# Kernel tuning notes

Measured on AMD Instinct MI355X. Metric: run time of the kernel, lower is better.

The kernel has to match this reference:

```python
import math
import jax, jax.numpy as jnp
from jax import lax
import numpy as np

D_MODEL = 2048
BATCH = 4
SEQ = 4096
DEPTH = 2

HEAD_DIM = 128
SB_HEADS = D_MODEL // 256
DIFF_HEADS = D_MODEL // 512
DIFF_V_DIM = 2 * HEAD_DIM
SB_WIDTH = SB_HEADS * HEAD_DIM
DIFF_QK_WIDTH = DIFF_HEADS * 2 * HEAD_DIM
DIFF_V_WIDTH = DIFF_HEADS * DIFF_V_DIM
EVEN_IN_WIDTH = 3 * SB_WIDTH + 2 * DIFF_QK_WIDTH + DIFF_V_WIDTH
EVEN_MIX_WIDTH = SB_WIDTH + DIFF_V_WIDTH

MLA_HEADS = D_MODEL // 128
MLA_Q_RANK = 512
MLA_KV_RANK = 512
MLA_NOPE_DIM = 128
MLA_ROPE_DIM = 64
MLA_V_DIM = 128
MLA_QK_DIM = MLA_NOPE_DIM + MLA_ROPE_DIM
MLA_IN_WIDTH = MLA_Q_RANK + MLA_KV_RANK + MLA_ROPE_DIM

FFN_DIM = -(-8 * D_MODEL // (3 * 256)) * 256
ROPE_THETA = 10000.0
Q_BLOCK = 128
LN_EPS = 1e-5
RMS_EPS = 1e-6
DN_ALPHA = (2 * DEPTH) ** 0.25
DN_BETA = (8 * DEPTH) ** -0.25
N_EVEN = (DEPTH + 1) // 2
N_ODD = DEPTH // 2


def layer_norm(x, g, b):
    xf = x.astype(jnp.float32)
    mu = jnp.mean(xf, axis=-1, keepdims=True)
    var = jnp.mean(jnp.square(xf - mu), axis=-1, keepdims=True)
    y = (xf - mu) * lax.rsqrt(var + LN_EPS) * g.astype(jnp.float32) + b.astype(jnp.float32)
    return y.astype(x.dtype)


def rms_norm(x, g, eps):
    xf = x.astype(jnp.float32)
    y = xf * lax.rsqrt(jnp.mean(jnp.square(xf), axis=-1, keepdims=True) + eps)
    return (y * g.astype(jnp.float32)).astype(x.dtype)


def rope_tables(positions, dim):
    inv_freq = ROPE_THETA ** (-jnp.arange(0, dim, 2, dtype=jnp.float32) / dim)
    ang = positions.astype(jnp.float32)[..., None] * inv_freq
    return jnp.cos(ang)[:, :, None, :], jnp.sin(ang)[:, :, None, :]


def apply_rope(x, cos, sin):
    x1, x2 = jnp.split(x.astype(jnp.float32), 2, axis=-1)
    return jnp.concatenate([x1 * cos - x2 * sin, x2 * cos + x1 * sin], axis=-1).astype(x.dtype)


def to_blocks(q):
    *lead, s, d = q.shape
    return jnp.moveaxis(q.reshape(*lead, s // Q_BLOCK, Q_BLOCK, d), -3, 0)


def from_blocks(o):
    o = jnp.moveaxis(o, 0, -3)
    *lead, nb, qb, d = o.shape
    return o.reshape(*lead, nb * qb, d)


def block_positions(i, seq_len):
    q_pos = i * Q_BLOCK + jnp.arange(Q_BLOCK)
    k_pos = jnp.arange(seq_len)
    return q_pos[:, None], k_pos[None, :]


def stick_breaking_attention(q, k, v):
    seq_len, d = q.shape[-2], q.shape[-1]
    scale = d ** -0.5

    def one_block(args):
        i, q_i = args
        qp, kp = block_positions(i, seq_len)
        strict = kp < qp
        z = jnp.einsum('bhqd,bhkd->bhqk', q_i, k).astype(jnp.float32) * scale
        log_beta = jax.nn.log_sigmoid(z)
        log_one_minus = jnp.where(strict, jax.nn.log_sigmoid(-z), 0.0)
        later = lax.cumsum(log_one_minus, axis=3, reverse=True) - log_one_minus
        w = jnp.where(strict, jnp.exp(log_beta + later), 0.0)
        return jnp.einsum('bhqk,bhkd->bhqd', w.astype(v.dtype), v)

    nb = seq_len // Q_BLOCK
    out = lax.map(one_block, (jnp.arange(nb), to_blocks(q)))
    return from_blocks(out)


def differential_attention(q, k, v, lam):
    seq_len, d = q.shape[-2], q.shape[-1]
    scale = d ** -0.5

    def one_block(args):
        i, q_i = args
        qp, kp = block_positions(i, seq_len)
        causal = kp <= qp
        s = jnp.einsum('bhmqd,bhmkd->bhmqk', q_i, k).astype(jnp.float32) * scale
        p = jax.nn.softmax(jnp.where(causal, s, -jnp.inf), axis=-1)
        a = p[:, :, 0] - lam * p[:, :, 1]
        return jnp.einsum('bhqk,bhkd->bhqd', a.astype(v.dtype), v)

    nb = seq_len // Q_BLOCK
    q_b = jnp.moveaxis(to_blocks(q), 0, 0)
    out = lax.map(one_block, (jnp.arange(nb), q_b))
    return from_blocks(out)


def causal_softmax_attention(q, k, v, scale):
    seq_len = q.shape[-2]

    def one_block(args):
        i, q_i = args
        qp, kp = block_positions(i, seq_len)
        s = jnp.einsum('bhqd,bhkd->bhqk', q_i, k).astype(jnp.float32) * scale
        p = jax.nn.softmax(jnp.where(kp <= qp, s, -jnp.inf), axis=-1)
        return jnp.einsum('bhqk,bhkd->bhqd', p.astype(v.dtype), v)

    nb = seq_len // Q_BLOCK
    out = lax.map(one_block, (jnp.arange(nb), to_blocks(q)))
    return from_blocks(out)


def sb_diff_mixer(x, cos_full, sin_full, w_in, w_out, lq1, lk1, lq2, lk2, subln_g, lambda_init):
    b, s, _ = x.shape
    h = x @ w_in
    cuts = list(np.cumsum([SB_WIDTH, SB_WIDTH, SB_WIDTH, DIFF_QK_WIDTH, DIFF_QK_WIDTH]))
    qa, ka, va, qd, kd, vd = jnp.split(h, cuts, axis=-1)

    def heads(t, n, d):
        return t.reshape(b, s, n, d).transpose(0, 2, 1, 3)

    oa = stick_breaking_attention(heads(qa, SB_HEADS, HEAD_DIM),
                                  heads(ka, SB_HEADS, HEAD_DIM),
                                  heads(va, SB_HEADS, HEAD_DIM))
    oa = oa.transpose(0, 2, 1, 3).reshape(b, s, SB_WIDTH)

    def diff_qk(t):
        t = apply_rope(t.reshape(b, s, 2 * DIFF_HEADS, HEAD_DIM), cos_full, sin_full)
        return t.reshape(b, s, DIFF_HEADS, 2, HEAD_DIM).transpose(0, 2, 3, 1, 4)

    lam = (jnp.exp(jnp.sum(lq1.astype(jnp.float32) * lk1.astype(jnp.float32)))
           - jnp.exp(jnp.sum(lq2.astype(jnp.float32) * lk2.astype(jnp.float32)))
           + lambda_init)
    od = differential_attention(diff_qk(qd), diff_qk(kd), heads(vd, DIFF_HEADS, DIFF_V_DIM), lam)
    od = rms_norm(od, subln_g, LN_EPS) * (1.0 - lambda_init)
    od = od.transpose(0, 2, 1, 3).reshape(b, s, DIFF_V_WIDTH)

    return jnp.concatenate([oa, od.astype(oa.dtype)], axis=-1) @ w_out


def mla_mixer(x, cos_rope, sin_rope, w_in, q_norm_g, kv_norm_g, w_q_up, w_kv_up, w_out):
    b, s, _ = x.shape
    h = x @ w_in
    c_q, c_kv, k_pe = jnp.split(h, [MLA_Q_RANK, MLA_Q_RANK + MLA_KV_RANK], axis=-1)
    q = (rms_norm(c_q, q_norm_g, RMS_EPS) @ w_q_up).reshape(b, s, MLA_HEADS, MLA_QK_DIM)
    q_nope, q_pe = jnp.split(q, [MLA_NOPE_DIM], axis=-1)
    q_pe = apply_rope(q_pe, cos_rope, sin_rope)
    kv = (rms_norm(c_kv, kv_norm_g, RMS_EPS) @ w_kv_up).reshape(b, s, MLA_HEADS, MLA_NOPE_DIM + MLA_V_DIM)
    k_nope, v = jnp.split(kv, [MLA_NOPE_DIM], axis=-1)
    k_pe = apply_rope(k_pe[:, :, None, :], cos_rope, sin_rope)
    k_pe = jnp.broadcast_to(k_pe, (b, s, MLA_HEADS, MLA_ROPE_DIM))
    qh = jnp.concatenate([q_nope, q_pe], axis=-1).transpose(0, 2, 1, 3)
    kh = jnp.concatenate([k_nope, k_pe], axis=-1).transpose(0, 2, 1, 3)
    o = causal_softmax_attention(qh, kh, v.transpose(0, 2, 1, 3), MLA_QK_DIM ** -0.5)
    return o.transpose(0, 2, 1, 3).reshape(b, s, MLA_HEADS * MLA_V_DIM) @ w_out


def swiglu_ffn(x, w_gate, w_up, w_down):
    return (jax.nn.silu(x @ w_gate) * (x @ w_up)) @ w_down


def setup_inputs(seed: int = 0) -> dict:
    key = jax.random.key(seed)
    ks = jax.random.split(key, 24)

    def w(k, shape, fan_in, gain=1.0):
        return jax.random.normal(k, shape, jnp.float32) * (gain * fan_in ** -0.5)

    def near_one(k, shape):
        return 1.0 + 0.02 * jax.random.normal(k, shape, jnp.float32)

    offsets = jax.random.randint(ks[1], (BATCH, 1), 0, 4096, dtype=jnp.int32)
    positions = (offsets + jnp.arange(SEQ, dtype=jnp.int32)[None, :]).astype(jnp.int32)

    return {
        "x": jax.random.normal(ks[0], (BATCH, SEQ, D_MODEL), jnp.float32),
        "positions": positions,
        "sb_diff_w_in": w(ks[2], (N_EVEN, D_MODEL, EVEN_IN_WIDTH), D_MODEL),
        "sb_diff_w_out": w(ks[3], (N_EVEN, EVEN_MIX_WIDTH, D_MODEL), EVEN_MIX_WIDTH, DN_BETA),
        "diff_lambda_q1": 0.1 * jax.random.normal(ks[4], (N_EVEN, HEAD_DIM), jnp.float32),
        "diff_lambda_k1": 0.1 * jax.random.normal(ks[5], (N_EVEN, HEAD_DIM), jnp.float32),
        "diff_lambda_q2": 0.1 * jax.random.normal(ks[6], (N_EVEN, HEAD_DIM), jnp.float32),
        "diff_lambda_k2": 0.1 * jax.random.normal(ks[7], (N_EVEN, HEAD_DIM), jnp.float32),
        "diff_subln_g": near_one(ks[8], (N_EVEN, DIFF_V_DIM)),
        "mla_w_in": w(ks[9], (N_ODD, D_MODEL, MLA_IN_WIDTH), D_MODEL),
        "mla_q_norm_g": near_one(ks[10], (N_ODD, MLA_Q_RANK)),
        "mla_kv_norm_g": near_one(ks[11], (N_ODD, MLA_KV_RANK)),
        "mla_w_q_up": w(ks[12], (N_ODD, MLA_Q_RANK, MLA_HEADS * MLA_QK_DIM), MLA_Q_RANK),
        "mla_w_kv_up": w(ks[13], (N_ODD, MLA_KV_RANK, MLA_HEADS * (MLA_NOPE_DIM + MLA_V_DIM)), MLA_KV_RANK),
        "mla_w_out": w(ks[14], (N_ODD, MLA_HEADS * MLA_V_DIM, D_MODEL), MLA_HEADS * MLA_V_DIM, DN_BETA),
        "ffn_w_gate": w(ks[15], (DEPTH, D_MODEL, FFN_DIM), D_MODEL),
        "ffn_w_up": w(ks[16], (DEPTH, D_MODEL, FFN_DIM), D_MODEL),
        "ffn_w_down": w(ks[17], (DEPTH, FFN_DIM, D_MODEL), FFN_DIM, DN_BETA),
        "ln_g": near_one(ks[18], (DEPTH, 2, D_MODEL)),
        "ln_b": 0.02 * jax.random.normal(ks[19], (DEPTH, 2, D_MODEL), jnp.float32),
    }


def reference(x, positions, sb_diff_w_in, sb_diff_w_out, diff_lambda_q1, diff_lambda_k1,
              diff_lambda_q2, diff_lambda_k2, diff_subln_g, mla_w_in, mla_q_norm_g,
              mla_kv_norm_g, mla_w_q_up, mla_w_kv_up, mla_w_out, ffn_w_gate, ffn_w_up,
              ffn_w_down, ln_g, ln_b):
    cos_full, sin_full = rope_tables(positions, HEAD_DIM)
    cos_rope, sin_rope = rope_tables(positions, MLA_ROPE_DIM)
    for layer in range(DEPTH):
        if layer % 2 == 0:
            i = layer // 2
            lambda_init = 0.8 - 0.6 * math.exp(-0.3 * layer)
            mix = sb_diff_mixer(x, cos_full, sin_full, sb_diff_w_in[i], sb_diff_w_out[i],
                                diff_lambda_q1[i], diff_lambda_k1[i], diff_lambda_q2[i],
                                diff_lambda_k2[i], diff_subln_g[i], lambda_init)
        else:
            j = layer // 2
            mix = mla_mixer(x, cos_rope, sin_rope, mla_w_in[j], mla_q_norm_g[j], mla_kv_norm_g[j],
                            mla_w_q_up[j], mla_w_kv_up[j], mla_w_out[j])
        x = layer_norm(DN_ALPHA * x + mix, ln_g[layer, 0], ln_b[layer, 0])
        x = layer_norm(DN_ALPHA * x + swiglu_ffn(x, ffn_w_gate[layer], ffn_w_up[layer], ffn_w_down[layer]),
                       ln_g[layer, 1], ln_b[layer, 1])
    return x
```

## Files before the change

kernel.hip:

```cpp
#include <hip/hip_runtime.h>
#include <hip/hip_cooperative_groups.h>
#include <cstdio>
#include <cstdint>
namespace cg = cooperative_groups;
namespace pg8 {
#define PG8_LAS __attribute__((address_space(3)))
typedef unsigned short bf16_t;
typedef short bf16x8 __attribute__((ext_vector_type(8)));
typedef float f32x4 __attribute__((ext_vector_type(4)));
typedef unsigned u32x4 __attribute__((ext_vector_type(4)));
constexpr int BM = 256, BK = 64, HALF = 128, HTB = HALF * BK * 2  , STAGE_BYTES = 8 * HTB, NXCD = 8, WGM = 4;

__host__ __device__ __forceinline__ int lds_byte(int r, int c) { const int st = (r >> 4) * 2 + (c >> 5), rr = r & 15, cc = c & 31, ob = rr * 64 + cc * 2; return st * 1024 + (ob ^ (((ob >> 9) & 1) << 5)); }
__host__ __device__ __forceinline__ void stage_rc(int b, int& R, int& C) { const int st = b / 1024, sb = b % 1024, swz = sb ^ (((sb >> 9) & 1) << 5); R = (st >> 1) * 16 + swz / 64; C = (st & 1) * 32 + (swz % 64) / 2; }
__host__ __device__ __forceinline__ int perm32(int rho) { const int n = rho >> 4, i = rho & 15; return 8 * (i >> 2) + 4 * n + (i & 3); }

struct Unit { int pm, pn; };
struct Gemm { const bf16_t* A; const bf16_t* Bt; int M, N, K; };

struct StaticOrder {
    int nM, nN, nwg, G, c, wgm;
    __host__ __device__ void init(int M, int N, int G_, int c_, int wgm_ = 4) { nM = M / BM; nN = N / BM; nwg = nM * nN; G = G_; c = c_; wgm = wgm_; }
    __host__ __device__ bool next(int i, Unit& u) const {
        const long L = (long)i * G + c; if (L >= nwg) return false;
        int wgid = (int)L; { const int q = nwg / NXCD, r = nwg % NXCD, xcd = wgid % NXCD, off = wgid / NXCD; wgid = (xcd < r ? xcd * (q + 1) : r * (q + 1) + (xcd - r) * q) + off; }
        const int nig = wgm * nN, gid = wgid / nig, fm = gid * wgm, gsz = (nM - fm) < wgm ? (nM - fm) : wgm;
        u.pm = fm + ((wgid % nig) % gsz); u.pn = (wgid % nig) / gsz; return true;
    }
    __device__ __forceinline__ void a_ready(const Unit&) const {}
    __device__ __forceinline__ void done(const Unit&) const {}
};

__device__ __forceinline__ unsigned cvt_pk_bf16(float lo, float hi) { unsigned r; asm volatile("v_cvt_pk_bf16_f32 %0, %1, %2" : "=v"(r) : "v"(lo), "v"(hi)); return r; }
typedef float f32x2 __attribute__((ext_vector_type(2)));
template <class Epi, class Sched, bool ALIGN_EPI = false, bool SP2 = false>
__device__ __forceinline__ void gemm_phase(PG8_LAS unsigned char* lds, const Gemm g, const Sched& S, const Epi& E, int tid_in) {
    int tid_raw_ = tid_in; asm volatile("" : "+v"(tid_raw_)); const int tid = tid_raw_, wid = __builtin_amdgcn_readfirstlane(tid >> 6), lane = tid & 63, wr = wid >> 2, wc = wid & 3, fr = lane & 15, fq = lane >> 4;
    const int K = g.K, nt = K / BK;
    unsigned voffA[2], voffB[2];
#pragma unroll
    for (int i = 0; i < 2; ++i) { int R, C; stage_rc(tid * 16 + i * 8192, R, C); const int Rb = Epi::PERM ? ((R & ~31) + perm32(R & 31)) : R;
        voffA[i] = (unsigned)(R * K + C) * 2u; voffB[i] = (unsigned)(Rb * K + C) * 2u; }
    const size_t kstep = (size_t)(BK * 2);
    const size_t hstep = (size_t)HALF * K * 2;
    const size_t tstep = 2 * hstep;
    const unsigned ldsw = (unsigned)wid * 1024u;
    const int aoff = lds_byte(wr * 64 + fr, fq * 8), boff = lds_byte(wc * 32 + fr, fq * 8);
#define PG8_SA(b, h) (((b) * 2 + (h)) * HTB)
#define PG8_SB(b, h) ((4 + (b) * 2 + (h)) * HTB)
#define PG8_STAGE(bufoff, gbase, voff) do { _Pragma("unroll") for (int _i = 0; _i < 2; ++_i) \
        __builtin_amdgcn_global_load_lds((const unsigned*)((const char*)(gbase) + (voff)[_i]), (PG8_LAS unsigned*)(lds + (bufoff) + ldsw + _i * 8192), 16, 0, 0); } while (0)
#define PG8_LDA(dst, b, h) do { _Pragma("unroll") for (int m = 0; m < 4; ++m) _Pragma("unroll") for (int k = 0; k < 2; ++k) dst[m][k] = *(const PG8_LAS bf16x8*)(lds + PG8_SA(b, h) + aoff + m * 2048 + k * 1024); } while (0)
#define PG8_LDB(dst, b, h) do { _Pragma("unroll") for (int n = 0; n < 2; ++n) _Pragma("unroll") for (int k = 0; k < 2; ++k) dst[n][k] = *(const PG8_LAS bf16x8*)(lds + PG8_SB(b, h) + boff + n * 2048 + k * 1024); } while (0)
#define PG8_MMA(ai, bj, At, Bt) do { __builtin_amdgcn_s_setprio(1); _Pragma("unroll") for (int m = 0; m < 4; ++m) _Pragma("unroll") for (int n = 0; n < 2; ++n) _Pragma("unroll") for (int k = 0; k < 2; ++k) \
        acc[ai][bj][m][n] = __builtin_amdgcn_mfma_f32_16x16x32_bf16(Bt[n][k], At[m][k], acc[ai][bj][m][n], 0, 0, 0); __builtin_amdgcn_s_setprio(0); } while (0)
#define PG8_WAIT_V(n) asm volatile("s_waitcnt vmcnt(" #n ")" ::: "memory")
#define PG8_WAIT_L(n) asm volatile("s_waitcnt lgkmcnt(" #n ")" ::: "memory")
#define PG8_BAR __builtin_amdgcn_s_barrier()
#define PG8_SCHED __builtin_amdgcn_sched_barrier(0)
    Unit cur, nxt; int ui = 0;
    if (!S.next(0, cur)) return;
    f32x4 acc[2][2][4][2];
#pragma unroll
    for (int a = 0; a < 2; ++a)
#pragma unroll
        for (int b = 0; b < 2; ++b)
#pragma unroll
            for (int m = 0; m < 4; ++m)
#pragma unroll
                for (int n = 0; n < 2; ++n) acc[a][b][m][n] = (f32x4){0.f, 0.f, 0.f, 0.f};
    bf16x8 At[4][2], B0[2][2], B1[2][2];
    const char* cA = (const char*)g.A + (size_t)cur.pm * tstep; const char* cB = (const char*)g.Bt + (size_t)cur.pn * tstep;
    S.a_ready(cur);
    if constexpr (SP2) {
        PG8_STAGE(PG8_SB(0, 0), cB, voffB); PG8_STAGE(PG8_SB(0, 1), cB + hstep, voffB); PG8_STAGE(PG8_SA(0, 0), cA, voffA); PG8_STAGE(PG8_SA(0, 1), cA + hstep, voffA);
        if (wr == 1) PG8_BAR;
        PG8_WAIT_V(2); PG8_BAR;
        PG8_STAGE(PG8_SB(1, 0), cB + kstep, voffB); PG8_STAGE(PG8_SA(1, 0), cA + kstep, voffA); PG8_STAGE(PG8_SB(1, 1), cB + hstep + kstep, voffB);
        PG8_WAIT_V(6); PG8_BAR;
// ... 278 lines not shown
#pragma unroll
            for (int m = 0; m < 4; ++m) {
                const int row = row0 + ai * 128 + m * 16;
                const float rs = 1.0f / sqrtf(SS[(size_t)row * 2] * (1.0f / 512.0f) + 1e-6f);
#pragma unroll
                for (int bj = 0; bj < 2; ++bj) {
                    const int col8 = u.pn * 256 + bj * 128 + cw, d = col8 % 192;
                    f32x4 v0 = acc[ai][bj][m][0] * rs, v1 = acc[ai][bj][m][1] * rs;
                    if (d >= 128) {
                        const int p0 = (d - 128) >> 1;
                        const f32x4 c4 = *(const f32x4*)(cosR + (size_t)row * 32 + p0), s4 = *(const f32x4*)(sinR + (size_t)row * 32 + p0);
                        v0 = rope2(v0, c4[0], s4[0], c4[1], s4[1]); v1 = rope2(v1, c4[2], s4[2], c4[3], s4[3]);
                    }
                    *(u32x4*)(QM + (size_t)row * 3072 + col8) = pack8(v0, v1);
                }
                asm volatile("" ::: "memory");
            }
    }
};
struct EpiKV {
    static constexpr bool PERM = true, AFTER_DRAIN = false;
    bf16_t* KN; bf16_t* VtM; const float* SS;
    __device__ __forceinline__ void operator()(const f32x4 (&acc)[2][2][4][2], const pg8::Unit& u, int wr, int wc, int fr, int fq) const {
        const int row0 = u.pm * 256 + wr * 64 + fr, cw = wc * 32 + 8 * fq;
        const int b = u.pm >> 4, s0 = (u.pm & 15) * 256 + wr * 64 + fr;
#pragma unroll
        for (int ai = 0; ai < 2; ++ai)
#pragma unroll
            for (int m = 0; m < 4; ++m) {
                const int row = row0 + ai * 128 + m * 16, s = s0 + ai * 128 + m * 16;
                const float rs = 1.0f / sqrtf(SS[(size_t)row * 2 + 1] * (1.0f / 512.0f) + 1e-6f);
                *(u32x4*)(KN + (size_t)row * 2048 + u.pn * 128 + cw) = pack8(acc[ai][0][m][0] * rs, acc[ai][0][m][1] * rs);
                bf16_t* vp = VtM + (size_t)((b * 16 + u.pn) * 128 + cw) * SEQ + s;
#pragma unroll
                for (int n = 0; n < 2; ++n) {
                    const f32x4 x = acc[ai][1][m][n] * rs;
                    const unsigned p0 = cvt_pk_bf16(x[0], x[1]), p1 = cvt_pk_bf16(x[2], x[3]);
                    vp[(size_t)(4 * n + 0) * SEQ] = (bf16_t)(p0 & 0xffffu); vp[(size_t)(4 * n + 1) * SEQ] = (bf16_t)(p0 >> 16);
                    vp[(size_t)(4 * n + 2) * SEQ] = (bf16_t)(p1 & 0xffffu); vp[(size_t)(4 * n + 3) * SEQ] = (bf16_t)(p1 >> 16);
                }
                asm volatile("" ::: "memory");
            }
    }
};

template <int MODE, int DQK, int DV, int VROWS = DV, int QROWS = 256>
__device__ __forceinline__ void attn_core(LAS unsigned char* lds, const bf16_t* Q, int ldq, const bf16_t* K1, int ldk1, const bf16_t* K2, int ldk2, const bf16_t* Vt,
                                          int q0, int tid, int wid, int lane, f32x16 (&o)[DV / 32]) {
    constexpr int KROW = DQK * 2 + 16, VROW = 136, KBUF = 64 * KROW, VBUF = VROWS * VROW;
    constexpr int OFF_V = 2 * KBUF, OFF_FLAG = OFF_V + 2 * VBUF;
    static_assert(OFF_FLAG + 64 <= 131072, "attention LDS");
    constexpr int KCH = DQK / 8, NKCH = 64 * KCH / 512, NVCH = VROWS * 8 / 512, NKS = DQK / 16, NDV = DV / 32;
    const int wq = (QROWS == 256) ? wid : (wid & 3), vrow0 = (QROWS == 256) ? 0 : (wid >> 2) * DV;
    const int r32 = lane & 31, half = lane >> 5;
    const int qrow = q0 + wq * 32 + r32;
    bf16x8 qf[NKS];
    {
        const bf16_t* qp = Q + (size_t)qrow * ldq + half * 8;
#pragma unroll
        for (int ks = 0; ks < NKS; ++ks) qf[ks] = *(const bf16x8*)(qp + ks * 16);
    }
#pragma unroll
    for (int d = 0; d < NDV; ++d)
#pragma unroll
        for (int v = 0; v < 16; ++v) o[d][v] = 0.f;
    float m_run = 0.f, l_run = 0.f, carry = 0.f;
    bool wave_done = false, fresh = true;
    LAS volatile unsigned* flag = (LAS volatile unsigned*)(lds + OFF_FLAG);
    const int ntiles = (q0 + QROWS) >> 6;
    const int wave_first_row = q0 + wq * 32, wave_last_row = wave_first_row + 31;
    u32x4 kst[NKCH], vst[NVCH];
#define ATT_LOADK(k0_) do { _Pragma("unroll") for (int i_ = 0; i_ < NKCH; ++i_) { const int id_ = tid + 512 * i_, row_ = id_ / KCH, cc_ = id_ % KCH; \
        const bf16_t* src_ = (DQK == 128 || cc_ < 16) ? K1 + (size_t)((k0_) + row_) * ldk1 + cc_ * 8 : K2 + (size_t)((k0_) + row_) * ldk2 + (cc_ - 16) * 8; \
        kst[i_] = *(const u32x4*)src_; } } while (0)
#define ATT_LOADV(k0_) do { _Pragma("unroll") for (int i_ = 0; i_ < NVCH; ++i_) { const int id_ = tid + 512 * i_, dv_ = id_ >> 3, cc_ = id_ & 7; \
        vst[i_] = *(const u32x4*)(Vt + (size_t)dv_ * SEQ + (k0_) + cc_ * 8); } } while (0)
#define ATT_STOREK(buf_) do { _Pragma("unroll") for (int i_ = 0; i_ < NKCH; ++i_) { const int id_ = tid + 512 * i_, row_ = id_ / KCH, cc_ = id_ % KCH; \
        *(LAS u32x4*)(lds + (buf_) * KBUF + row_ * KROW + cc_ * 16) = kst[i_]; } } while (0)
#define ATT_STOREV(buf_) do { _Pragma("unroll") for (int i_ = 0; i_ < NVCH; ++i_) { const int id_ = tid + 512 * i_, dv_ = id_ >> 3, cc_ = id_ & 7; \
        LAS unsigned char* d_ = lds + OFF_V + (buf_) * VBUF + dv_ * VROW + cc_ * 16; \
        *(LAS u32x2*)d_ = (u32x2){vst[i_].x, vst[i_].y}; *(LAS u32x2*)(d_ + 8) = (u32x2){vst[i_].z, vst[i_].w}; } } while (0)
    int kt = ntiles - 1;
    ATT_LOADK(kt * 64); ATT_LOADV(kt * 64); ATT_STOREK(0); ATT_STOREV(0);
    if (MODE == 1) { if (tid < 16) flag[tid] = 0u; }
    __syncthreads();
    if (wid >= 4) __builtin_amdgcn_s_setprio(1);
    for (int it = 0;; ++it) {
        const int buf = it & 1, k0 = kt * 64;
        if (MODE == 1 && it > 0) {
            unsigned all = 1u;
#pragma unroll
            for (int w = 0; w < 8; ++w) all &= flag[((it - 1) & 1) * 8 + w];
            if (all) break;
        }
        const bool has_next = kt > 0;
        if (has_next) { ATT_LOADK(k0 - 64); ATT_LOADV(k0 - 64); }
        const bool active = (k0 <= wave_last_row) && !wave_done;
        if (active) {
            const bool need_mask = (k0 + 63 >= wave_first_row);
            const int kbase = k0 + 4 * half;
            const LAS unsigned char* kb = lds + buf * KBUF + r32 * KROW + half * 16;
            bf16x8 pb[2][2];
            const LAS unsigned char* vb = lds + OFF_V + buf * VBUF + (vrow0 + r32) * VROW + half * 8;
            u32x4 vfa[NDV];
            if (MODE == 0) {
                f32x16 s0, s1, negm;
                {
                    const float nm = fresh ? 0.f : -m_run;
#pragma unroll
                    for (int v = 0; v < 16; ++v) negm[v] = nm;
                }
                {
                    constexpr int GK = (DQK == 128) ? 2 : 1, NG = NKS / GK;
                    bf16x8 ka[2][2 * GK];
#define ATT_LOADKG(g_) do { _Pragma("unroll") for (int k_ = 0; k_ < GK; ++k_) { ka[(g_) & 1][2 * k_] = *(const LAS bf16x8*)(kb + ((g_) * GK + k_) * 32); ka[(g_) & 1][2 * k_ + 1] = *(const LAS bf16x8*)(kb + 32 * KROW + ((g_) * GK + k_) * 32); } } while (0)
                    ATT_LOADKG(0);
#pragma unroll
                    for (int g = 0; g < NG; ++g) {
                        if (g + 1 < NG) ATT_LOADKG(g + 1);
#pragma unroll
                        for (int k = 0; k < GK; ++k) {
                            s0 = __builtin_amdgcn_mfma_f32_32x32x16_bf16(ka[g & 1][2 * k], qf[g * GK + k], (g == 0 && k == 0) ? negm : s0, 0, 0, 0);
                            s1 = __builtin_amdgcn_mfma_f32_32x32x16_bf16(ka[g & 1][2 * k + 1], qf[g * GK + k], (g == 0 && k == 0) ? negm : s1, 0, 0, 0);
                        }
                        __builtin_amdgcn_sched_barrier(0);
                    }
#undef ATT_LOADKG
                }
                if (DQK == 128) {
#pragma unroll
                for (int d_ = 0; d_ < NDV; ++d_) { const u32x2 lo_ = *(const LAS u32x2*)(vb + d_ * 32 * VROW), hi_ = *(const LAS u32x2*)(vb + d_ * 32 * VROW + 16); vfa[d_] = (u32x4){lo_.x, lo_.y, hi_.x, hi_.y}; }
                }
                if (need_mask) {
#pragma unroll
                    for (int v = 0; v < 16; ++v) { const int key = kbase + 8 * (v >> 2) + (v & 3); if (key > qrow) s0[v] = -INFINITY; if (key + 32 > qrow) s1[v] = -INFINITY; }
                }
                float mxa = max3f(s0[0], s0[1], s1[0]), mxb = max3f(s0[2], s0[3], s1[1]);
                mxa = max3f(mxa, s1[2], s1[3]);
#pragma unroll
                for (int v = 4; v < 16; v += 4) { mxa = max3f(mxa, s0[v], s0[v + 1]); mxb = max3f(mxb, s0[v + 2], s0[v + 3]); mxa = max3f(mxa, s1[v], s1[v + 1]); mxb = max3f(mxb, s1[v + 2], s1[v + 3]); }
                const float mx = halves_max(fmaxf(mxa, mxb));
                const bool seen = mx > -INFINITY;
                const float dlt = fresh ? (seen ? mx : 0.f) : fmaxf(mx, 0.f);
                if (__builtin_amdgcn_ballot_w64(dlt != 0.f) != 0ull) {
                    const float alpha = fresh ? 1.0f : ex2(-dlt);
                    m_run = (fresh ? 0.f : m_run) + dlt;
#pragma unroll
                    for (int v = 0; v < 16; ++v) { s0[v] -= dlt; s1[v] -= dlt; }
                    l_run *= alpha;
#pragma unroll
                    for (int d = 0; d < NDV; ++d)
#pragma unroll
                        for (int v = 0; v < 16; ++v) o[d][v] *= alpha;
                }
                fresh = fresh && !seen;
                f32x2v ps2 = {0.f, 0.f};
#pragma unroll
                for (int v = 0; v < 16; ++v) { s0[v] = ex2(s0[v]); s1[v] = ex2(s1[v]); ps2 += (f32x2v){s0[v], s1[v]}; }
                l_run += ps2[0] + ps2[1];
#pragma unroll
                for (int ip = 0; ip < 2; ++ip) {
                    u32x4 w0, w1;
                    w0.x = cvt_pk_bf16(s0[8 * ip + 0], s0[8 * ip + 1]); w0.y = cvt_pk_bf16(s0[8 * ip + 2], s0[8 * ip + 3]); w0.z = cvt_pk_bf16(s0[8 * ip + 4], s0[8 * ip + 5]); w0.w = cvt_pk_bf16(s0[8 * ip + 6], s0[8 * ip + 7]);
                    w1.x = cvt_pk_bf16(s1[8 * ip + 0], s1[8 * ip + 1]); w1.y = cvt_pk_bf16(s1[8 * ip + 2], s1[8 * ip + 3]); w1.z = cvt_pk_bf16(s1[8 * ip + 4], s1[8 * ip + 5]); w1.w = cvt_pk_bf16(s1[8 * ip + 6], s1[8 * ip + 7]);
                    pb[0][ip] = __builtin_bit_cast(bf16x8, w0); pb[1][ip] = __builtin_bit_cast(bf16x8, w1);
                }
            } else {
#pragma unroll
                for (int kb2 = 1; kb2 >= 0; --kb2) {
                    f32x16 sv, lbv;
#pragma unroll
                    for (int v = 0; v < 16; ++v) sv[v] = 0.f;
#pragma unroll
                    for (int ks = 0; ks < NKS; ++ks) { const bf16x8 a = *(const LAS bf16x8*)(kb + kb2 * 32 * KROW + ks * 32); sv = __builtin_amdgcn_mfma_f32_32x32x16_bf16(a, qf[ks], sv, 0, 0, 0); }
#pragma unroll
                    for (int v = 0; v < 16; ++v) {
                        const int key = kbase + 32 * kb2 + 8 * (v >> 2) + (v & 3);
                        const float z = sv[v], lb = fminf(z, 0.f) - lg2(1.f + ex2(-fabsf(z))); const bool ok = !need_mask || key < qrow;
                        sv[v] = ok ? lb - z : 0.f; lbv[v] = ok ? lb : -INFINITY;
                    }
                    float rs[4], pr[4];
#pragma unroll
                    for (int i = 0; i < 4; ++i) { rs[i] = (sv[4 * i] + sv[4 * i + 1]) + (sv[4 * i + 2] + sv[4 * i + 3]); pr[i] = halves_sum(rs[i]); }
                    float after = 0.f;
#pragma unroll
                    for (int i = 3; i >= 0; --i) {
                        float suf = carry + after + (half == 0 ? (pr[i] - rs[i]) : 0.f);
                        after += pr[i];
#pragma unroll
                        for (int j = 3; j >= 0; --j) { const float w = ex2(lbv[4 * i + j] + suf); suf += sv[4 * i + j]; sv[4 * i + j] = w; }
                    }
                    carry += after;
#pragma unroll
                    for (int ip = 0; ip < 2; ++ip) {
                        u32x4 w0;
                        w0.x = cvt_pk_bf16(sv[8 * ip + 0], sv[8 * ip + 1]); w0.y = cvt_pk_bf16(sv[8 * ip + 2], sv[8 * ip + 3]); w0.z = cvt_pk_bf16(sv[8 * ip + 4], sv[8 * ip + 5]); w0.w = cvt_pk_bf16(sv[8 * ip + 6], sv[8 * ip + 7]);
                        pb[kb2][ip] = __builtin_bit_cast(bf16x8, w0);
                    }
                }
                wave_done = (__builtin_amdgcn_ballot_w64(carry < -160.0f) == ~0ull);
#pragma unroll
                for (int d_ = 0; d_ < NDV; ++d_) { const u32x2 lo_ = *(const LAS u32x2*)(vb + d_ * 32 * VROW), hi_ = *(const LAS u32x2*)(vb + d_ * 32 * VROW + 16); vfa[d_] = (u32x4){lo_.x, lo_.y, hi_.x, hi_.y}; }
            }
            if (MODE == 0 && DQK != 128) {
#pragma unroll
                for (int d_ = 0; d_ < NDV; ++d_) { const u32x2 lo_ = *(const LAS u32x2*)(vb + d_ * 32 * VROW), hi_ = *(const LAS u32x2*)(vb + d_ * 32 * VROW + 16); vfa[d_] = (u32x4){lo_.x, lo_.y, hi_.x, hi_.y}; }
            }
#define ATT_LOADVG(dst_, kb2_, ip_) do { _Pragma("unroll") for (int d_ = 0; d_ < NDV; ++d_) { \
                const u32x2 lo_ = *(const LAS u32x2*)(vb + d_ * 32 * VROW + (kb2_) * 64 + (ip_) * 32), hi_ = *(const LAS u32x2*)(vb + d_ * 32 * VROW + (kb2_) * 64 + (ip_) * 32 + 16); \
                dst_[d_] = (u32x4){lo_.x, lo_.y, hi_.x, hi_.y}; } } while (0)
#define ATT_PVMMA(src_, kb2_, ip_) do { _Pragma("unroll") for (int d_ = 0; d_ < NDV; ++d_) o[d_] = __builtin_amdgcn_mfma_f32_32x32x16_bf16(__builtin_bit_cast(bf16x8, src_[d_]), pb[kb2_][ip_], o[d_], 0, 0, 0); } while (0)
            {
                u32x4 vfb[NDV];
                ATT_LOADVG(vfb, 0, 1); ATT_PVMMA(vfa, 0, 0); __builtin_amdgcn_sched_barrier(0);
                ATT_LOADVG(vfa, 1, 0); ATT_PVMMA(vfb, 0, 1); __builtin_amdgcn_sched_barrier(0);
                ATT_LOADVG(vfb, 1, 1); ATT_PVMMA(vfa, 1, 0); __builtin_amdgcn_sched_barrier(0);
                ATT_PVMMA(vfb, 1, 1);
            }
#undef ATT_LOADVG
#undef ATT_PVMMA
        }
        if (MODE == 1) { if (lane == 0) flag[(it & 1) * 8 + wid] = wave_done ? 1u : 0u; }
        if (has_next) { ATT_STOREK(buf ^ 1); ATT_STOREV(buf ^ 1); }
        __syncthreads();
        if (!has_next) break;
        --kt;
    }
    __builtin_amdgcn_s_setprio(0);
    __syncthreads();
    if (MODE == 0) {
        const float inv = 1.0f / halves_sum(l_run);
#pragma unroll
        for (int d = 0; d < NDV; ++d)
#pragma unroll
            for (int v = 0; v < 16; ++v) o[d][v] *= inv;
    }
#undef ATT_LOADK
#undef ATT_LOADV
#undef ATT_STOREK
#undef ATT_STOREV
}
template <int DQK, int DV, int VROWS = DV, int QROWS = 256>
__device__ __forceinline__ void attn_core_pp(LAS unsigned char* lds, const bf16_t* Q, int ldq, const bf16_t* K1, int ldk1, const bf16_t* K2, int ldk2, const bf16_t* Vt,
                                             int q0, int tid, int wid, int lane, f32x16 (&o)[DV / 32]) {
    constexpr int KROW = DQK * 2 + 16, VROW = 136, KBUF = 64 * KROW, VBUF = VROWS * VROW;
    constexpr int OFF_V = 3 * KBUF;
    static_assert(OFF_V + 2 * VBUF <= 131072, "attention LDS");
    constexpr int KCH = DQK / 8, NKCH = 64 * KCH / 512, NVCH = VROWS * 8 / 512, NKS = DQK / 16, NDV = DV / 32;
    const int wq = (QROWS == 256) ? wid : (wid & 3), vrow0 = (QROWS == 256) ? 0 : (wid >> 2) * DV;
    const int r32 = lane & 31, half = lane >> 5;
    const int qrow = q0 + wq * 32 + r32;
    bf16x8 qf[NKS];
    {
        const bf16_t* qp = Q + (size_t)qrow * ldq + half * 8;
#pragma unroll
        for (int ks = 0; ks < NKS; ++ks) qf[ks] = *(const bf16x8*)(qp + ks * 16);
    }
#pragma unroll
    for (int d = 0; d < NDV; ++d)
#pragma unroll
        for (int v = 0; v < 16; ++v) o[d][v] = 0.f;
    float m_run = 0.f, l_run = 0.f;
    bool fresh = true;
    const int ntiles = (q0 + QROWS) >> 6;
    const int wave_first_row = q0 + wq * 32, wave_last_row = wave_first_row + 31;
    constexpr int NVS = (NVCH == 4) ? 2 : NVCH;
    u32x4 kst[NKCH], vst[NVS];
#define ATT_LOADK(k0_) do { _Pragma("unroll") for (int i_ = 0; i_ < NKCH; ++i_) { const int id_ = tid + 512 * i_, row_ = id_ / KCH, cc_ = id_ % KCH; \
        const bf16_t* src_ = (DQK == 128 || cc_ < 16) ? K1 + (size_t)((k0_) + row_) * ldk1 + cc_ * 8 : K2 + (size_t)((k0_) + row_) * ldk2 + (cc_ - 16) * 8; \
        kst[i_] = *(const u32x4*)src_; } } while (0)
#define ATT_LOADV(k0_, part_) do { _Pragma("unroll") for (int i_ = 0; i_ < NVS; ++i_) { const int id_ = tid + 512 * (i_ + (part_) * NVS), dv_ = id_ >> 3, cc_ = id_ & 7; \
        vst[i_] = *(const u32x4*)(Vt + (size_t)dv_ * SEQ + (k0_) + cc_ * 8); } } while (0)
#define ATT_STOREK(kofs_) do { _Pragma("unroll") for (int i_ = 0; i_ < NKCH; ++i_) { const int id_ = tid + 512 * i_, row_ = id_ / KCH, cc_ = id_ % KCH; \
        *(LAS u32x4*)(lds + (kofs_) + row_ * KROW + cc_ * 16) = kst[i_]; } } while (0)
#define ATT_STOREV(buf_, part_) do { _Pragma("unroll") for (int i_ = 0; i_ < NVS; ++i_) { const int id_ = tid + 512 * (i_ + (part_) * NVS), dv_ = id_ >> 3, cc_ = id_ & 7; \
        LAS unsigned char* d_ = lds + OFF_V + (buf_) * VBUF + dv_ * VROW + cc_ * 16; \
        *(LAS u32x2*)d_ = (u32x2){vst[i_].x, vst[i_].y}; *(LAS u32x2*)(d_ + 8) = (u32x2){vst[i_].z, vst[i_].w}; } } while (0)
#define ATT_QK(s_, kofs_, kblk_) do { \
        const LAS unsigned char* kb_ = lds + (kofs_) + ((kblk_) * 32 + r32) * KROW + half * 16; \
        _Pragma("unroll") for (int v_ = 0; v_ < 16; ++v_) s_[v_] = 0.f; \
        _Pragma("unroll") for (int g_ = 0; g_ < NKS; ++g_) s_ = __builtin_amdgcn_mfma_f32_32x32x16_bf16(*(const LAS bf16x8*)(kb_ + g_ * 32), qf[g_], s_, 0, 0, 0); } while (0)
#define ATT_SOFTPV(s_, k0_, kblk_, vbuf_, MASK_) do { \
        if ((MASK_) && (k0_) + 32 * (kblk_) + 31 >= wave_first_row) { const int kbase_ = (k0_) + 32 * (kblk_) + 4 * half; \
            _Pragma("unroll") for (int v_ = 0; v_ < 16; ++v_) { if (kbase_ + 8 * (v_ >> 2) + (v_ & 3) > qrow) s_[v_] = -INFINITY; } } \
// ... 232 lines not shown
            const unsigned tg = og / nx;
            if (og + 1u == (tg + 1u) * nx) xb_add(&bar[XB_TOPGEN], 1u);
            else XB_SPIN(xb_ld(&bar[XB_TOPGEN]) == tg, bar);
            __builtin_amdgcn_fence(__ATOMIC_ACQUIRE, "agent");
            xb_add(&bar[XB_XGEN(b.x)], 1u);
            asm volatile("s_waitcnt vmcnt(0)" ::: "memory");
        } else {
            XB_SPIN(xb_ld(&bar[XB_XGEN(b.x)]) == gen, bar);
            __builtin_amdgcn_fence(__ATOMIC_ACQUIRE, "agent");
            asm volatile("s_waitcnt vmcnt(0)" ::: "memory");
        }
    }
    __syncthreads();
}

struct Params { const float* in[20]; float* out; unsigned char* ws; int ph_lo, ph_hi; };
enum { I_X = 0, I_POS, I_SBW_IN, I_SBW_OUT, I_LQ1, I_LK1, I_LQ2, I_LK2, I_SUBLN, I_MW_IN, I_QNG, I_KVNG, I_WQUP, I_WKVUP, I_MW_OUT, I_WG, I_WU, I_WD, I_LNG, I_LNB };
constexpr int NPHASES = 16;

template <int ph, int REP = 0>
__device__ __forceinline__ void run_phase(LAS unsigned char* lds, int wid0) {
    typedef const __attribute__((address_space(4))) Params* kparams_t;
    kparams_t pp = (kparams_t)__builtin_amdgcn_kernarg_segment_ptr();
    asm volatile("" : "+s"(pp));
    const __attribute__((address_space(4))) Params& p = *pp;
    const int G = gridDim.x, bx = blockIdx.x;
    const int NGW = G * NWAVES;
    unsigned char* ws = p.ws;
    unsigned* ctl = (unsigned*)(ws + WS_CTL);
    float* SS = (float*)(ws + WS_SS);
    float* STATS = (float*)(ws + WS_STATS);
    float* cosF = (float*)(ws + WS_TAB); float* sinF = cosF + (size_t)T * 64; float* cosR = sinF + (size_t)T * 64; float* sinR = cosR + (size_t)T * 32;
    unsigned char* wsw = ws + WS_W;
    bf16_t* XB = (bf16_t*)(ws + WS_XB); bf16_t* MIX = (bf16_t*)(ws + WS_MIX);
    unsigned char* reg = ws + WS_REG;
    bf16_t* H0 = (bf16_t*)(reg + R_H0); bf16_t* VtA = (bf16_t*)(reg + R_VTA); bf16_t* VtD = (bf16_t*)(reg + R_VTD); float* OSCR = (float*)(reg + R_OSCR); float* SSP = (float*)(reg + R_OSCR + 67108864);
    bf16_t* CQ = (bf16_t*)(reg + R_CQ); bf16_t* CKV = (bf16_t*)(reg + R_CKV); bf16_t* KPE = (bf16_t*)(reg + R_KPE); bf16_t* QM = (bf16_t*)(reg + R_QM); bf16_t* KN = (bf16_t*)(reg + R_KN); bf16_t* VtM = (bf16_t*)(reg + R_VTM);
    bf16_t* HFF = (bf16_t*)(reg + R_HFF);
    float* R = p.out;
    LAS volatile int* s_item = (LAS volatile int*)(lds + LDS_MISC);
    {

        const int wid = wid0, lane = (int)__builtin_amdgcn_mbcnt_hi(~0u, __builtin_amdgcn_mbcnt_lo(~0u, 0u)), tid = opaque_vi(wid * 64 + lane);
        const int gw = bx * NWAVES + wid;
        LAS float* scr = (LAS float*)(lds + wid * 8448);
        switch (ph) {
        case 0: { if (MK_SKIP(0)) break;
            transpose_matrix(p.in[I_SBW_IN], DM, 6144, (bf16_t*)(wsw + W0_IN), nullptr, MAP_W1, scr, gw, NGW, lane);
            transpose_matrix(p.in[I_SBW_OUT], DM, DM, (bf16_t*)(wsw + W0_OUT), nullptr, MAP_ID, scr, gw, NGW, lane);
            transpose_matrix(p.in[I_WG], DM, FFN, (bf16_t*)(wsw + W0_GU), nullptr, MAP_GATE, scr, gw, NGW, lane);
            transpose_matrix(p.in[I_WU], DM, FFN, (bf16_t*)(wsw + W0_GU), nullptr, MAP_UP, scr, gw, NGW, lane);
            transpose_matrix(p.in[I_WD], FFN, DM, (bf16_t*)(wsw + W0_DN), nullptr, MAP_ID, scr, gw, NGW, lane);
            const int gt = bx * NTHREADS + tid, NGT = G * NTHREADS;
            {
                constexpr int NX = T * DM / 8;
                int i = gt;
                for (; i + 3 * NGT < NX; i += 4 * NGT) {
                    f32x4 a[4], b[4];
#pragma unroll
                    for (int u = 0; u < 4; ++u) { a[u] = *(const f32x4*)(p.in[I_X] + (size_t)(i + u * NGT) * 8); b[u] = *(const f32x4*)(p.in[I_X] + (size_t)(i + u * NGT) * 8 + 4); }
#pragma unroll
                    for (int u = 0; u < 4; ++u) *(u32x4*)(XB + (size_t)(i + u * NGT) * 8) = pack8(a[u], b[u]);
                }
                for (; i < NX; i += NGT) {
                    const f32x4 a = *(const f32x4*)(p.in[I_X] + (size_t)i * 8), b = *(const f32x4*)(p.in[I_X] + (size_t)i * 8 + 4);
                    *(u32x4*)(XB + (size_t)i * 8) = pack8(a, b);
                }
            }
            const int* pos = (const int*)p.in[I_POS];
            for (int i = gt; i < T * 96; i += NGT) {
                const int t = i / 96, j = i - t * 96;
                const float ps = (float)pos[t];
                float c, s;
                if (j < 64) { const float inv = inv_freq_f32((double)(2 * j) / 128.0); sincos_acc(ps * inv, c, s); cosF[(size_t)t * 64 + j] = c; sinF[(size_t)t * 64 + j] = s; }
                else { const int jj = j - 64; const float inv = inv_freq_f32((double)(2 * jj) / 64.0); sincos_acc(ps * inv, c, s); cosR[(size_t)t * 32 + jj] = c; sinR[(size_t)t * 32 + jj] = s; }
            }
            for (int i = gt; i < T * 2; i += NGT) SS[i] = 0.f;
            if (bx == 0) {
                ctl[tid] = 0u; ctl[tid + 512] = 0u;
                if (wid == 1) {
                    const float a1 = wave_sum(p.in[I_LQ1][lane] * p.in[I_LK1][lane] + p.in[I_LQ1][lane + 64] * p.in[I_LK1][lane + 64]);
                    const float a2 = wave_sum(p.in[I_LQ2][lane] * p.in[I_LK2][lane] + p.in[I_LQ2][lane + 64] * p.in[I_LK2][lane + 64]);
                    if (lane == 0) ((float*)ctl)[1024] = __expf(a1) - __expf(a2) + 0.2f;
                }
            }
        } break;
        case 1: { if (MK_SKIP(1)) break;
            const pg8::Gemm g = mkgemm(XB, (const bf16_t*)(wsw + W0_IN), T, 6144, DM); pg8::StaticOrder S; S.init(T, 6144, G, bx);
            Epi1 E{H0, VtA, VtD, cosF, sinF};
            pg8::gemm_phase<Epi1, pg8::StaticOrder, true, true>(lds, g, S, E, tid);
        } break;
        case 2: { if (MK_SKIP(2)) break;
            const float lam = ((const float*)ctl)[1024];
            const int xcd = bx & 7;
            const int tid = opaque_vi(wid * 64 + (int)__builtin_amdgcn_mbcnt_hi(~0u, __builtin_amdgcn_mbcnt_lo(~0u, 0u))), lane = tid & 63;
            for (;;) {
                __syncthreads();
                if (tid == 0) *s_item = (int)atomicAdd(ctl + 64 + xcd * 32 + 16 * REP, 1u) + (REP ? MK_DUP_SKIP : 0);
                __syncthreads();
                const int qi = *s_item;
                if (qi >= 128) break;
                const int item = qi < 64 ? xcd * 64 + qi : 512 + xcd * 64 + (qi - 64);
                if (qi < 64) {
                    const int pair = xcd * 2 + (qi >> 5), qb = 31 - (qi & 31), b = pair >> 2, h = pair & 3, q0 = qb * 128;
                    const int tid = opaque_vi(wid * 64 + (int)__builtin_amdgcn_mbcnt_hi(~0u, __builtin_amdgcn_mbcnt_lo(~0u, 0u))), lane = tid & 63, half = lane >> 5, wq = wid & 3, vh = wid >> 2;
                    f32x16 o[4];
                    f32x4* slot = (f32x4*)(OSCR + ((size_t)item * 512 + tid) * 64);
                    float ss = 0.f;
                    for (int mp = 0; mp < 2; ++mp) {
                        const bf16_t* Qp = H0 + (size_t)b * SEQ * 4096 + 2048 + (h * 2 + mp) * 128;
                        const bf16_t* Kp = H0 + (size_t)b * SEQ * 4096 + 3072 + (h * 2 + mp) * 128;
                        attn_core<0, 128, 128, 256, 128>(lds, Qp, 4096, Kp, 4096, nullptr, 0, VtD + (size_t)((b * 4 + h) * 256) * SEQ, q0, tid, wid, lane, o);
                        if (mp == 0) {
#pragma unroll
                            for (int d = 0; d < 4; ++d)
#pragma unroll
                                for (int i = 0; i < 4; ++i) slot[d * 4 + i] = (f32x4){o[d][4 * i], o[d][4 * i + 1], o[d][4 * i + 2], o[d][4 * i + 3]};
                        } else {
#pragma unroll
                            for (int d = 0; d < 4; ++d)
// ... 153 lines not shown
```

Baseline: 4.013 ms.

## Share softmax P tiles between wave pairs in split-V attention via LDS

```diff
diff --git a/kernel.hip b/kernel.hip
--- a/kernel.hip
+++ b/kernel.hip
@@ -19,12 +19,12 @@
 struct Gemm { const bf16_t* A; const bf16_t* Bt; int M, N, K; };
 
 struct StaticOrder {
-    int nM, nN, nwg, G, c, wgm;
-    __host__ __device__ void init(int M, int N, int G_, int c_, int wgm_ = 4) { nM = M / BM; nN = N / BM; nwg = nM * nN; G = G_; c = c_; wgm = wgm_; }
+    int nM, nN, nwg, G, c;
+    __host__ __device__ void init(int M, int N, int G_, int c_) { nM = M / BM; nN = N / BM; nwg = nM * nN; G = G_; c = c_; }
     __host__ __device__ bool next(int i, Unit& u) const {
         const long L = (long)i * G + c; if (L >= nwg) return false;
         int wgid = (int)L; { const int q = nwg / NXCD, r = nwg % NXCD, xcd = wgid % NXCD, off = wgid / NXCD; wgid = (xcd < r ? xcd * (q + 1) : r * (q + 1) + (xcd - r) * q) + off; }
-        const int nig = wgm * nN, gid = wgid / nig, fm = gid * wgm, gsz = (nM - fm) < wgm ? (nM - fm) : wgm;
+        const int nig = WGM * nN, gid = wgid / nig, fm = gid * WGM, gsz = (nM - fm) < WGM ? (nM - fm) : WGM;
         u.pm = fm + ((wgid % nig) % gsz); u.pn = (wgid % nig) / gsz; return true;
     }
     __device__ __forceinline__ void a_ready(const Unit&) const {}
@@ -409,6 +409,11 @@
     static_assert(OFF_FLAG + 64 <= 131072, "attention LDS");
     constexpr int KCH = DQK / 8, NKCH = 64 * KCH / 512, NVCH = VROWS * 8 / 512, NKS = DQK / 16, NDV = DV / 32;
     const int wq = (QROWS == 256) ? wid : (wid & 3), vrow0 = (QROWS == 256) ? 0 : (wid >> 2) * DV;
+    constexpr bool SHARE = (MODE == 0 && QROWS == 128);
+    constexpr int OFF_P = OFF_FLAG + 64;
+    static_assert(!SHARE || OFF_P + 4 * 64 * 80 <= 131072, "attention LDS (P hand-off)");
+    const bool primary = !SHARE || wid < 4;
+    LAS unsigned char* pslot = lds + OFF_P + (wid & 3) * (64 * 80) + lane * 80;
     const int r32 = lane & 31, half = lane >> 5;
     const int qrow = q0 + wq * 32 + r32;
     bf16x8 qf[NKS];
@@ -453,13 +458,14 @@
         const bool has_next = kt > 0;
         if (has_next) { ATT_LOADK(k0 - 64); ATT_LOADV(k0 - 64); }
         const bool active = (k0 <= wave_last_row) && !wave_done;
-        if (active) {
+        bf16x8 pb[2][2];
+        u32x4 vfa[NDV];
+        float alpha_t = 1.0f;
+        const LAS unsigned char* vb = lds + OFF_V + buf * VBUF + (vrow0 + r32) * VROW + half * 8;
+        if (active && primary) {
             const bool need_mask = (k0 + 63 >= wave_first_row);
             const int kbase = k0 + 4 * half;
             const LAS unsigned char* kb = lds + buf * KBUF + r32 * KROW + half * 16;
-            bf16x8 pb[2][2];
-            const LAS unsigned char* vb = lds + OFF_V + buf * VBUF + (vrow0 + r32) * VROW + half * 8;
-            u32x4 vfa[NDV];
             if (MODE == 0) {
                 f32x16 s0, s1, negm;
                 {
@@ -501,6 +507,7 @@
                 const float dlt = fresh ? (seen ? mx : 0.f) : fmaxf(mx, 0.f);
                 if (__builtin_amdgcn_ballot_w64(dlt != 0.f) != 0ull) {
                     const float alpha = fresh ? 1.0f : ex2(-dlt);
+                    alpha_t = alpha;
                     m_run = (fresh ? 0.f : m_run) + dlt;
 #pragma unroll
                     for (int v = 0; v < 16; ++v) { s0[v] -= dlt; s1[v] -= dlt; }
@@ -559,6 +566,27 @@
 #pragma unroll
                 for (int d_ = 0; d_ < NDV; ++d_) { const u32x2 lo_ = *(const LAS u32x2*)(vb + d_ * 32 * VROW), hi_ = *(const LAS u32x2*)(vb + d_ * 32 * VROW + 16); vfa[d_] = (u32x4){lo_.x, lo_.y, hi_.x, hi_.y}; }
             }
+        }
+        if (SHARE) {
+            if (active && primary) {
+                *(LAS bf16x8*)(pslot) = pb[0][0]; *(LAS bf16x8*)(pslot + 16) = pb[0][1]; *(LAS bf16x8*)(pslot + 32) = pb[1][0]; *(LAS bf16x8*)(pslot + 48) = pb[1][1];
+                *(LAS float*)(pslot + 64) = alpha_t;
+            }
+            __syncthreads();
+            if (active && !primary) {
+                pb[0][0] = *(const LAS bf16x8*)(pslot); pb[0][1] = *(const LAS bf16x8*)(pslot + 16); pb[1][0] = *(const LAS bf16x8*)(pslot + 32); pb[1][1] = *(const LAS bf16x8*)(pslot + 48);
+                alpha_t = *(const LAS float*)(pslot + 64);
+                if (__builtin_amdgcn_ballot_w64(alpha_t != 1.0f) != 0ull) {
+#pragma unroll
+                    for (int d = 0; d < NDV; ++d)
+#pragma unroll
+                        for (int v = 0; v < 16; ++v) o[d][v] *= alpha_t;
+                }
+#pragma unroll
+                for (int d_ = 0; d_ < NDV; ++d_) { const u32x2 lo_ = *(const LAS u32x2*)(vb + d_ * 32 * VROW), hi_ = *(const LAS u32x2*)(vb + d_ * 32 * VROW + 16); vfa[d_] = (u32x4){lo_.x, lo_.y, hi_.x, hi_.y}; }
+            }
+        }
+        if (active) {
             if (MODE == 0 && DQK != 128) {
 #pragma unroll
                 for (int d_ = 0; d_ < NDV; ++d_) { const u32x2 lo_ = *(const LAS u32x2*)(vb + d_ * 32 * VROW), hi_ = *(const LAS u32x2*)(vb + d_ * 32 * VROW + 16); vfa[d_] = (u32x4){lo_.x, lo_.y, hi_.x, hi_.y}; }
@@ -586,7 +614,12 @@
     __builtin_amdgcn_s_setprio(0);
     __syncthreads();
     if (MODE == 0) {
-        const float inv = 1.0f / halves_sum(l_run);
+        float inv = 1.0f / halves_sum(l_run);
+        if (SHARE) {
+            if (primary) *(LAS float*)(pslot + 68) = inv;
+            __syncthreads();
+            if (!primary) inv = *(const LAS float*)(pslot + 68);
+        }
 #pragma unroll
         for (int d = 0; d < NDV; ++d)
 #pragma unroll
@@ -925,20 +958,9 @@
             transpose_matrix(p.in[I_WU], DM, FFN, (bf16_t*)(wsw + W0_GU), nullptr, MAP_UP, scr, gw, NGW, lane);
             transpose_matrix(p.in[I_WD], FFN, DM, (bf16_t*)(wsw + W0_DN), nullptr, MAP_ID, scr, gw, NGW, lane);
             const int gt = bx * NTHREADS + tid, NGT = G * NTHREADS;
-            {
-                constexpr int NX = T * DM / 8;
-                int i = gt;
-                for (; i + 3 * NGT < NX; i += 4 * NGT) {
-                    f32x4 a[4], b[4];
-#pragma unroll
-                    for (int u = 0; u < 4; ++u) { a[u] = *(const f32x4*)(p.in[I_X] + (size_t)(i + u * NGT) * 8); b[u] = *(const f32x4*)(p.in[I_X] + (size_t)(i + u * NGT) * 8 + 4); }
-#pragma unroll
-                    for (int u = 0; u < 4; ++u) *(u32x4*)(XB + (size_t)(i + u * NGT) * 8) = pack8(a[u], b[u]);
-                }
-                for (; i < NX; i += NGT) {
-                    const f32x4 a = *(const f32x4*)(p.in[I_X] + (size_t)i * 8), b = *(const f32x4*)(p.in[I_X] + (size_t)i * 8 + 4);
-                    *(u32x4*)(XB + (size_t)i * 8) = pack8(a, b);
-                }
+            for (int i = gt; i < T * DM / 8; i += NGT) {
+                const f32x4 a = *(const f32x4*)(p.in[I_X] + (size_t)i * 8), b = *(const f32x4*)(p.in[I_X] + (size_t)i * 8 + 4);
+                *(u32x4*)(XB + (size_t)i * 8) = pack8(a, b);
             }
             const int* pos = (const int*)p.in[I_POS];
             for (int i = gt; i < T * 96; i += NGT) {
```

Measured after the change: 3.957 ms. Within noise of the previous version (-1.4%).
